# Kernel optimization log

Measured on AMD Instinct MI355X. Metric: run time of the kernel, lower is better.

## Reference

```python
import math
import jax, jax.numpy as jnp
from jax import lax
import numpy as np

D_MODEL = 1024
BATCH = 4
SEQ = 8192
DEPTH = 1
DEC_BATCH = 32
DEC_SEQ = 4
PAST_LEN = 16384

DN_HEADS = 4
DN_DK = 128
DN_DV = 128
CONV_W = 4
DN_CHUNK = 64
DN_QK = DN_HEADS * DN_DK
DN_V = DN_HEADS * DN_DV
CONV_DIM = 2 * DN_QK + DN_V
SW_GROUPS = ((128, 1), (512, 4), (2048, 16))
SW_HEADS = 4
SW_DH = 64
SW_W = SW_HEADS * SW_DH
SW_BLOCK = 128
IN_SIZES = (DN_QK, DN_QK, DN_V, DN_HEADS, DN_HEADS, DN_V) + (SW_W,) * (3 * len(SW_GROUPS))
IN_DIM = sum(IN_SIZES)
MIX_OUT = DN_V + SW_W
MEM_LEN = 256
MEM_HEADS = 4
MEM_DH = D_MODEL // MEM_HEADS
PEER_HEADS = 8
PEER_NKEYS = 128
PEER_N = PEER_NKEYS * PEER_NKEYS
PEER_DQ = 256
PEER_DHALF = PEER_DQ // 2
PEER_TOPK = 16
PEER_BLOCK = 128
NORM_EPS = 1e-6


F32 = jnp.float32


def rmsnorm(x, g):
    xf = x.astype(F32)
    y = xf * lax.rsqrt(jnp.mean(xf * xf, axis=-1, keepdims=True) + NORM_EPS)
    return (y * g.astype(F32)).astype(x.dtype)


def l2norm(x):
    xf = x.astype(F32)
    return xf * lax.rsqrt(jnp.sum(xf * xf, axis=-1, keepdims=True) + NORM_EPS)


def short_conv(x, buf, w):
    t = x.shape[1]
    xp = jnp.concatenate([buf.astype(x.dtype), x], axis=1)
    y = xp[:, 0:t] * w[0]
    for j in range(1, CONV_W):
        y = y + xp[:, j:j + t] * w[j]
    return jax.nn.silu(y), xp[:, t:]


def gated_delta_rule(q, k, v, g, beta, s0):
    bn, t, nh, dk = q.shape
    dv = v.shape[-1]
    c = DN_CHUNK
    pad = (-t) % c
    nc = (t + pad) // c

    def prep(a):
        a = jnp.pad(a, [(0, 0), (0, pad)] + [(0, 0)] * (a.ndim - 2))
        a = a.reshape((bn, nc, c) + a.shape[2:])
        return jnp.moveaxis(a, 3, 2)

    q, k, v, g, beta = prep(q), prep(k), prep(v), prep(g), prep(beta)
    gc = jnp.cumsum(g, axis=-1)
    idx = jnp.arange(c)
    causal = idx[:, None] >= idx[None, :]
    strict = idx[:, None] > idx[None, :]
    gam = jnp.exp(jnp.where(causal, gc[..., :, None] - gc[..., None, :], -jnp.inf))
    kb = k * beta[..., None]
    lmat = jnp.where(strict, jnp.einsum('bnhik,bnhjk->bnhij', kb, k) * gam, 0.0)
    eye = jnp.broadcast_to(jnp.eye(c, dtype=F32), lmat.shape)
    rhs = jnp.concatenate([v * beta[..., None], kb * jnp.exp(gc)[..., None]], axis=-1)
    sol = lax.linalg.triangular_solve(eye + lmat, rhs, left_side=True, lower=True, unit_diagonal=True)
    u0, wk = sol[..., :dv], sol[..., dv:]
    aqk = jnp.where(causal, jnp.einsum('bnhik,bnhjk->bnhij', q, k) * gam, 0.0)
    qg = q * jnp.exp(gc)[..., None]
    kd = k * jnp.exp(gc[..., -1:] - gc)[..., None]
    dlast = jnp.exp(gc[..., -1])

    def step(s, xs):
        u0_c, w_c, aqk_c, qg_c, kd_c, dl_c = xs
        u = u0_c - jnp.einsum('bhck,bhkv->bhcv', w_c, s)
        o = jnp.einsum('bhck,bhkv->bhcv', qg_c, s) + jnp.einsum('bhij,bhjv->bhiv', aqk_c, u)
        s = s * dl_c[..., None, None] + jnp.einsum('bhck,bhcv->bhkv', kd_c, u)
        return s, o

    xs = (jnp.moveaxis(u0, 1, 0), jnp.moveaxis(wk, 1, 0), jnp.moveaxis(aqk, 1, 0),
          jnp.moveaxis(qg, 1, 0), jnp.moveaxis(kd, 1, 0), jnp.moveaxis(dlast, 1, 0))
    s_fin, o = lax.scan(step, s0, xs)
    o = jnp.moveaxis(o, 0, 1)
    o = jnp.moveaxis(o, 2, 3).reshape(bn, nc * c, nh, dv)[:, :t]
    return o, s_fin


def deltanet_group(qa, ka, va, ag, bg, z, conv_buf, s0, conv_w, a_log, dt_bias, g_onorm):
    bn, t, _ = qa.shape
    act, conv_new = short_conv(jnp.concatenate([qa, ka, va], axis=-1), conv_buf, conv_w)
    q, k, v = jnp.split(act, [DN_QK, 2 * DN_QK], axis=-1)
    q = l2norm(q.reshape(bn, t, DN_HEADS, DN_DK)) * (DN_DK ** -0.5)
    k = l2norm(k.reshape(bn, t, DN_HEADS, DN_DK))
    v = v.reshape(bn, t, DN_HEADS, DN_DV).astype(F32)
    beta = jax.nn.sigmoid(bg.astype(F32))
    g = -jnp.exp(a_log.astype(F32)) * jax.nn.softplus(ag.astype(F32) + dt_bias.astype(F32))
    o, s_new = gated_delta_rule(q, k, v, g, beta, s0.astype(F32))
    o = rmsnorm(o, g_onorm) * jax.nn.silu(z.reshape(bn, t, DN_HEADS, DN_DV).astype(F32))
    return o.reshape(bn, t, DN_V).astype(qa.dtype), conv_new, s_new.astype(qa.dtype)


def dilated_prompt(q, k, v, window, dil):
    bn, t, nh, dh = q.shape
    ln = t // dil
    nb = -(-ln // SW_BLOCK)
    lp = nb * SW_BLOCK
    span = window // dil

    def sub(a):
        a = a.reshape(bn, ln, dil, nh, dh).transpose(0, 2, 1, 3, 4)
        a = jnp.pad(a, ((0, 0), (0, 0), (0, lp - ln), (0, 0), (0, 0)))
        return a.reshape(bn, dil, nb, SW_BLOCK, nh, dh)

    def band(a):
        prev = jnp.pad(a, ((0, 0), (0, 0), (1, 0), (0, 0), (0, 0), (0, 0)))[:, :, :-1]
        return jnp.concatenate([prev, a], axis=3)

    qs = sub(q)
    kk, vv = band(sub(k)), band(sub(v))
    s = jnp.einsum('brnqhc,brnkhc->brnhqk', qs, kk, preferred_element_type=F32) * (dh ** -0.5)
    qi = jnp.arange(SW_BLOCK)[:, None]
    ki = jnp.arange(2 * SW_BLOCK)[None, :]
    dist = SW_BLOCK + qi - ki
    kpos = (jnp.arange(nb)[:, None, None] - 1) * SW_BLOCK + ki[None]
    mask = (dist >= 0) & (dist <= span) & (kpos >= 0)
    s = jnp.where(mask[None, None, :, None], s, -jnp.inf)
    lse = jax.nn.logsumexp(s, axis=-1)
    p = jnp.exp(s - lse[..., None])
    o = jnp.einsum('brnhqk,brnkhc->brnqhc', p, vv.astype(F32))
    o = o.reshape(bn, dil, lp, nh, dh)[:, :, :ln].transpose(0, 2, 1, 3, 4).reshape(bn, t, nh, dh)
    lse = lse.transpose(0, 1, 2, 4, 3).reshape(bn, dil, lp, nh)[:, :, :ln]
    lse = lse.transpose(0, 2, 1, 3).reshape(bn, t, nh)
    return o, lse


def dilated_sample(q, k, v, buf, window, dil):
    bn, tn, nh, dh = q.shape
    wb = buf.shape[1]
    kc = jnp.concatenate([buf[:, :, 0].astype(k.dtype), k], axis=1)
    vc = jnp.concatenate([buf[:, :, 1].astype(v.dtype), v], axis=1)
    m = jnp.arange(window // dil + 1)
    j = wb + jnp.arange(tn)[:, None] - m[None, :] * dil
    valid = j >= 0
    jc = jnp.clip(j, 0)
    kg = kc[:, jc]
    vg = vc[:, jc]
    s = jnp.einsum('bthc,btmhc->bhtm', q, kg, preferred_element_type=F32) * (dh ** -0.5)
    s = jnp.where(valid[None, None], s, -jnp.inf)
    lse = jax.nn.logsumexp(s, axis=-1)
    p = jnp.exp(s - lse[..., None])
    o = jnp.einsum('bhtm,btmhc->bthc', p, vg.astype(F32))
    new_buf = jnp.stack([kc, vc], axis=2)[:, -min(window, wb + tn):]
    return o, lse.transpose(0, 2, 1), new_buf


def token_mixer(a, conv_buf, s0, wins, w_in, conv_w, a_log, dt_bias, g_onorm, w_out):
    bn, t, _ = a.shape
    proj = a @ w_in
    parts = jnp.split(proj, [int(o) for o in np.cumsum(IN_SIZES)[:-1]], axis=-1)
    qa, ka, va, ag, bg, z = parts[:6]
    sw = parts[6:]
    if conv_buf is None:
        conv_buf = jnp.zeros((bn, CONV_W - 1, CONV_DIM), a.dtype)
    if s0 is None:
        s0 = jnp.zeros((bn, DN_HEADS, DN_DK, DN_DV), F32)
    o_dn, conv_new, s_new = deltanet_group(qa, ka, va, ag, bg, z, conv_buf, s0,
                                           conv_w, a_log, dt_bias, g_onorm)
    outs, lses, wins_new = [], [], []
    for gi, (win, dil) in enumerate(SW_GROUPS):
        q, k, v = [p.reshape(bn, t, SW_HEADS, SW_DH) for p in sw[3 * gi:3 * gi + 3]]
        if wins is None:
            o, l = dilated_prompt(q, k, v, win, dil)
            nbuf = jnp.stack([k, v], axis=2)[:, -min(win, t):]
        else:
            o, l, nbuf = dilated_sample(q, k, v, wins[gi], win, dil)
        outs.append(o)
        lses.append(l)
        wins_new.append(nbuf)
    wgt = jax.nn.softmax(jnp.stack(lses, axis=0), axis=0)
    o_sw = jnp.sum(wgt[..., None] * jnp.stack(outs, axis=0), axis=0).reshape(bn, t, SW_W)
    y = jnp.concatenate([o_dn, o_sw.astype(a.dtype)], axis=-1) @ w_out
    return y, conv_new, s_new, wins_new


def memory_kv(mem, g_memkv, w_mkv):
    bn = mem.shape[0]
    return (rmsnorm(mem, g_memkv) @ w_mkv).reshape(bn, MEM_LEN, 2, MEM_HEADS, MEM_DH)


def mem_attend(c, kv, w_mq, w_mo):
    bn, t, _ = c.shape
    q = (c @ w_mq).reshape(bn, t, MEM_HEADS, MEM_DH)
    s = jnp.einsum('bthc,bmhc->bhtm', q, kv[:, :, 0], preferred_element_type=F32) * (MEM_DH ** -0.5)
    p = jax.nn.softmax(s, axis=-1)
    o = jnp.einsum('bhtm,bmhc->bthc', p, kv[:, :, 1].astype(F32))
    return o.reshape(bn, t, MEM_HEADS * MEM_DH).astype(c.dtype) @ w_mo


def peer(f, w_pq, sub_keys, expert_u, expert_v):
    bn, t, d = f.shape
    n = bn * t
    pad = (-n) % PEER_BLOCK
    flat = jnp.pad(f.reshape(n, d), ((0, pad), (0, 0))).reshape(-1, PEER_BLOCK, d)

    def block(xb):
        q = (xb @ w_pq).reshape(PEER_BLOCK, PEER_HEADS, 2, PEER_DHALF)
        s = jnp.einsum('thpc,hpnc->thpn', q, sub_keys, preferred_element_type=F32)
        sv, si = lax.top_k(s, PEER_TOPK)
        cand = sv[:, :, 0, :, None] + sv[:, :, 1, None, :]
        cv, ci = lax.top_k(cand.reshape(PEER_BLOCK, PEER_HEADS, PEER_TOPK * PEER_TOPK), PEER_TOPK)
        i1 = jnp.take_along_axis(si[:, :, 0], ci // PEER_TOPK, axis=-1)
        i2 = jnp.take_along_axis(si[:, :, 1], ci % PEER_TOPK, axis=-1)
        eid = i1 * PEER_NKEYS + i2
        gate = jax.nn.softmax(cv, axis=-1)
        hid = jax.nn.gelu(jnp.einsum('thkd,td->thk', expert_u[eid], xb, preferred_element_type=F32))
        out = jnp.einsum('thk,thkd->td', gate * hid, expert_v[eid].astype(F32))
        return out.astype(f.dtype)

    out = lax.map(block, flat)
    return out.reshape(-1, d)[:n].reshape(bn, t, d)


def layer(h, conv_buf, s0, wins, kv, g_mix, w_in, conv_w, a_log, dt_bias, g_onorm, w_out,
          g_memq, w_mq, w_mo, g_ffn, w_pq, sub_keys, expert_u, expert_v):
    mix, conv_new, s_new, wins_new = token_mixer(rmsnorm(h, g_mix), conv_buf, s0, wins, w_in,
                                                 conv_w, a_log, dt_bias, g_onorm, w_out)
    h = h + mix
    h = h + mem_attend(rmsnorm(h, g_memq), kv, w_mq, w_mo)
    h = h + peer(rmsnorm(h, g_ffn), w_pq, sub_keys, expert_u, expert_v)
    return h, conv_new, s_new, wins_new


def setup_inputs(seed: int = 0) -> dict:
    key = jax.random.key(seed)
    ks = iter(jax.random.split(key, 40))

    def nrm(shape, scale):
        return jax.random.normal(next(ks), shape, F32) * scale

    def gain(shape):
# ... rest of the reference not shown
```

## Files before the change

### kernel.hip

```cpp
#include <hip/hip_runtime.h>
#include <hip/hip_cooperative_groups.h>
#include <cstdio>
namespace cg = cooperative_groups;

typedef unsigned short u16;
typedef __attribute__((ext_vector_type(8))) short bf16x8;
typedef __attribute__((ext_vector_type(4))) float f32x4;
typedef __attribute__((ext_vector_type(2))) __bf16 bf2_t;

#define DI __device__ __forceinline__
#define MFMA(a, b, c) __builtin_amdgcn_mfma_f32_16x16x32_bf16((a), (b), (c), 0, 0, 0)

constexpr int MP = 32768, MS = 128, MT = 32896;
constexpr int NP = 4352;
constexpr int SEQ = 8192;
constexpr float EPS = 1e-6f;
constexpr size_t DN_ITEM = 73728;

constexpr size_t O_YP = 0, O_YS = 33554432, O_PDELTA = 33685504, O_PCONV = 33947648, O_PW1 = 33966080,
                 O_PW2 = 34228224, O_PW3 = 35276800, O_PMEM = 39471104, O_SDELTA = 41568256, O_SCONV = 43665408,
                 O_SW1 = 43812864, O_SW2 = 45910016, O_SW3 = 54298624;

struct Params {
  const float *x_prompt, *x_sample, *state_delta, *state_conv, *cw1, *cw2, *cw3, *cache_mem, *mem_prompt;
  const float *g_mix, *w_in, *conv_w, *a_log, *dt_bias, *g_onorm, *w_out, *g_memq, *g_memkv, *w_mq, *w_mkv, *w_mo;
  const float *g_ffn, *w_pq, *sub_keys, *expert_u, *expert_v, *g_final;
  float* out;
  u16 *WtIn, *WtOut, *WtMq, *WtMkv, *WtMo, *WtPq, *subkb, *Amem;
  unsigned char* E8;
  float* rs;
  float *gb, *ssq1, *ssq2, *dl;
  u16 *Kb, *VTf;
  u16* proj;
  float *h1, *h2;
  u16* pq;
  char* dnops;
  u16 *A0, *A1, *qb, *attn, *A2;
  int* eid;
  float* gate;
  u16 *vT, *osw, *odn, *Amix;
  float* lse;
};

#define AS1 __attribute__((address_space(1)))
template <typename T> DI T* G(T* q) { return q; }
typedef const bf16x8 AS1* gb8p;
typedef const u16 AS1* gu16p;
typedef __attribute__((ext_vector_type(4))) unsigned u32x4;
DI u16 f2bf(float x) { unsigned u = __float_as_uint(x); u += 0x7fffu + ((u >> 16) & 1u); return (u16)(u >> 16); }
DI float bf2f(u16 h) { return __uint_as_float(((unsigned)h) << 16); }
DI unsigned pack2(float a, float b) { return (unsigned)f2bf(a) | ((unsigned)f2bf(b) << 16); }
DI float bflo(unsigned d) { return __uint_as_float(d << 16); }
DI float bfhi(unsigned d) { return __uint_as_float(d & 0xffff0000u); }
DI bf16x8 pack8(f32x4 a, f32x4 b) {
  uint4 r; r.x = pack2(a[0], a[1]); r.y = pack2(a[2], a[3]); r.z = pack2(b[0], b[1]); r.w = pack2(b[2], b[3]);
  return __builtin_bit_cast(bf16x8, r);
}
DI float wave_sum(float v) {
#pragma unroll
  for (int o = 32; o > 0; o >>= 1) v += __shfl_xor(v, o);
  return v;
}
DI float wave_max(float v) {
#pragma unroll
  for (int o = 32; o > 0; o >>= 1) v = fmaxf(v, __shfl_xor(v, o));
  return v;
}
DI float siluf(float x) { return x / (1.f + __expf(-x)); }
DI float geluf(float x) { return 0.5f * x * (1.f + tanhf(0.7978845608028654f * (x + 0.044715f * x * x * x))); }
DI int permk(int kg, int j) { return (j < 4) ? (kg * 4 + j) : (16 + kg * 4 + (j - 4)); }
DI void cvt8(const float* __restrict__ s, u16* __restrict__ d) {
  float4 a = *(const float4*)s, b = *(const float4*)(s + 4);
  uint4 r; r.x = pack2(a.x, a.y); r.y = pack2(a.z, a.w); r.z = pack2(b.x, b.y); r.w = pack2(b.z, b.w);
  *(uint4*)d = r;
}
DI unsigned ordf(float f) { unsigned u = __float_as_uint(f); return (u & 0x80000000u) ? ~u : (u | 0x80000000u); }
DI float unordf(unsigned k) { unsigned u = (k & 0x80000000u) ? (k & 0x7fffffffu) : ~k; return __uint_as_float(u); }
DI unsigned umax(unsigned a, unsigned b) { return a > b ? a : b; }
template <typename T> DI T sel4(int L, T a, T b, T c, T d) { return L == 0 ? a : (L == 1 ? b : (L == 2 ? c : d)); }

#define AS3 __attribute__((address_space(3)))
template <int MODE, int K>
DI void gemm_tile(const Params& p, const u16* __restrict__ A, int lda, const u16* __restrict__ Bt, int tm, int tn,
                          char* smem) {
  const int tid = threadIdx.x, lane = tid & 63, w = tid >> 6;
  const int wm = w >> 1, wn = w & 1, r = lane & 15, kg = lane >> 4;
  f32x4 acc[4][4];
#pragma unroll
  for (int i = 0; i < 4; ++i)
#pragma unroll
    for (int j = 0; j < 4; ++j) acc[i][j] = (f32x4){0.f, 0.f, 0.f, 0.f};
  const int lr = lane >> 2, lkg = (lane & 3) ^ (lane >> 4);
  gu16p gA[4], gB[4];
#pragma unroll
  for (int i = 0; i < 4; ++i) {
    const int sub = w * 4 + i, mt = sub >> 1, ks = sub & 1;
    gA[i] = (gu16p)A + (size_t)(tm * 128 + mt * 16 + lr) * lda + ks * 32 + lkg * 8;
    gB[i] = (gu16p)Bt + (size_t)(tn * 128 + mt * 16 + lr) * K + ks * 32 + lkg * 8;
  }
  const int frag_off = r * 64 + ((kg ^ (r >> 2)) * 16);
  __syncthreads();
#pragma unroll
  for (int i = 0; i < 4; ++i) {
    __builtin_amdgcn_global_load_lds((const unsigned AS1*)(gA[i]), (unsigned AS3*)(smem + (w * 4 + i) * 1024), 16, 0, 0);
    __builtin_amdgcn_global_load_lds((const unsigned AS1*)(gB[i]), (unsigned AS3*)(smem + 16384 + (w * 4 + i) * 1024), 16, 0, 0);
  }
#pragma unroll 2
  for (int k = 0; k < K / 64; ++k) {
    __syncthreads();
    if (k + 1 < K / 64) {
      char* st = smem + ((k + 1) & 1) * 32768;
#pragma unroll
      for (int i = 0; i < 4; ++i) {
        __builtin_amdgcn_global_load_lds((const unsigned AS1*)(gA[i] + (k + 1) * 64), (unsigned AS3*)(st + (w * 4 + i) * 1024), 16, 0, 0);
        __builtin_amdgcn_global_load_lds((const unsigned AS1*)(gB[i] + (k + 1) * 64), (unsigned AS3*)(st + 16384 + (w * 4 + i) * 1024), 16, 0, 0);
      }
    }
    const char* sa = smem + (k & 1) * 32768;
    const char* sb = sa + 16384;
#pragma unroll
    for (int ks = 0; ks < 2; ++ks) {
      bf16x8 af[4], bfr[4];
#pragma unroll
      for (int i = 0; i < 4; ++i) {
        af[i] = *(const bf16x8*)(sa + ((wm * 4 + i) * 2 + ks) * 1024 + frag_off);
        bfr[i] = *(const bf16x8*)(sb + ((wn * 4 + i) * 2 + ks) * 1024 + frag_off);
      }
#pragma unroll
      for (int mt = 0; mt < 4; ++mt)
#pragma unroll
        for (int nt = 0; nt < 4; ++nt) acc[mt][nt] = MFMA(bfr[nt], af[mt], acc[mt][nt]);
    }
  }
#pragma unroll
  for (int mt = 0; mt < 4; ++mt) {
    const int row = tm * 128 + wm * 64 + mt * 16 + r;
    float rs = 1.f, ssq = 0.f;
    if (MODE == 3) rs = rsqrtf(p.ssq1[row] * (1.f / 1024.f) + EPS);
    if (MODE == 5) rs = rsqrtf(p.ssq2[row] * (1.f / 1024.f) + EPS);
#pragma unroll
    for (int nt = 0; nt < 4; ++nt) {
      const int col = tn * 128 + wn * 64 + nt * 16 + kg * 4;
      f32x4 v = acc[mt][nt];
      if (MODE == 0) {
        uint2 o; o.x = pack2(v[0], v[1]); o.y = pack2(v[2], v[3]);
        *(uint2*)&p.proj[(size_t)row * NP + col] = o;
      } else if (MODE == 1) {
        *(float4*)&p.out[O_PMEM + (size_t)row * 2048 + col] = make_float4(v[0], v[1], v[2], v[3]);
      } else if (MODE == 2 || MODE == 4) {
        float4 rsd;
        const float* gn;
        if (MODE == 2) {
          rsd = (row < MP) ? *(const float4*)&p.x_prompt[(size_t)row * 1024 + col] : *(const float4*)&p.x_sample[(size_t)(row - MP) * 1024 + col];
          gn = p.g_memq;
        } else {
          rsd = *(const float4*)&p.h1[(size_t)row * 1024 + col];
          gn = p.g_ffn;
        }
        float4 h = make_float4(rsd.x + v[0], rsd.y + v[1], rsd.z + v[2], rsd.w + v[3]);
        float4 g4 = *(const float4*)&gn[col];
        ssq += h.x * h.x + h.y * h.y + h.z * h.z + h.w * h.w;
        uint2 o; o.x = pack2(h.x * g4.x, h.y * g4.y); o.y = pack2(h.z * g4.z, h.w * g4.w);
        if (MODE == 2) { *(float4*)&p.h1[(size_t)row * 1024 + col] = h; *(uint2*)&p.A1[(size_t)row * 1024 + col] = o; }
        else { *(float4*)&p.h2[(size_t)row * 1024 + col] = h; *(uint2*)&p.A2[(size_t)row * 1024 + col] = o; }
      } else if (MODE == 3) {
        uint2 o; o.x = pack2(v[0] * rs, v[1] * rs); o.y = pack2(v[2] * rs, v[3] * rs);
        *(uint2*)&p.qb[(size_t)row * 1024 + col] = o;
      } else {
        uint2 o; o.x = pack2(v[0] * rs, v[1] * rs); o.y = pack2(v[2] * rs, v[3] * rs);
        *(uint2*)&p.pq[(size_t)row * 2048 + col] = o;
      }
    }
    if (MODE == 2 || MODE == 4) {
      ssq += __shfl_xor(ssq, 16);
      ssq += __shfl_xor(ssq, 32);
      if (kg == 0) atomicAdd((MODE == 2) ? &p.ssq1[row] : &p.ssq2[row], ssq);
    }
  }
}

DI bool xcd_tile(int it, int nM, int nN, int& tm, int& tn) {
  const int per = gridDim.x >> 3;
  const int xcd = blockIdx.x & 7, li = blockIdx.x >> 3;
  const int i = (it * 8 + xcd) * per + li;
  if (i >= nM * nN) return false;
  const int panel = i / (8 * nN), within = i - panel * 8 * nN;
  const int rows = (nM - panel * 8) < 8 ? (nM - panel * 8) : 8;
  tn = within / rows;
  tm = panel * 8 + (within - tn * rows);
  return true;
}

DI void tr_tile(const float* __restrict__ W, int ldw, int nsrc0, u16* __restrict__ Wt, int K, int k0, int n0, float* tile) {
  const int tid = threadIdx.x;
  const int n = tid & 63, kq = tid >> 6;
  __syncthreads();
#pragma unroll
  for (int i = 0; i < 16; ++i) { int kk = kq + 4 * i; tile[kk * 65 + n] = W[(size_t)(k0 + kk) * ldw + nsrc0 + n]; }
  __syncthreads();
  const int nn = tid >> 2, ks = (tid & 3) * 16;
  unsigned o[8];
#pragma unroll
  for (int i = 0; i < 8; ++i) o[i] = pack2(tile[(ks + 2 * i) * 65 + nn], tile[(ks + 2 * i + 1) * 65 + nn]);
  u16* d = Wt + (size_t)(n0 + nn) * K + k0 + ks;
  *(uint4*)d = make_uint4(o[0], o[1], o[2], o[3]);
  *(uint4*)(d + 8) = make_uint4(o[4], o[5], o[6], o[7]);
}

DI void phase0(const Params& p, char* smem) {
  const int tid = threadIdx.x, lane = tid & 63, w = tid >> 6;
  const size_t gtid = (size_t)blockIdx.x * 256 + tid, gsz = (size_t)gridDim.x * 256;
  {
    const float* eu = p.expert_u;
    const float* ev = p.expert_v;
    unsigned char* e8 = p.E8;
    float* rsp = p.rs;
    const int sub = lane & 15, rq = lane >> 4;
    for (int er0 = (blockIdx.x * 4 + w) * 4; er0 < 32768; er0 += gridDim.x * 16) {
      const int er = er0 + rq;
      const float* src = (er < 16384) ? (eu + (size_t)er * 1024) : (ev + (size_t)(er - 16384) * 1024);
      float4 v[16];
      float am = 0.f;
#pragma unroll
      for (int i = 0; i < 16; ++i) {
        v[i] = *(const float4*)&src[(i >> 2) * 256 + sub * 16 + (i & 3) * 4];
        am = fmaxf(am, fmaxf(fmaxf(fabsf(v[i].x), fabsf(v[i].y)), fmaxf(fabsf(v[i].z), fabsf(v[i].w))));
      }
      am = fmaxf(am, __shfl_xor(am, 1)); am = fmaxf(am, __shfl_xor(am, 2));
      am = fmaxf(am, __shfl_xor(am, 4)); am = fmaxf(am, __shfl_xor(am, 8));
      const float sc = (am > 0.f) ? 224.f / am : 1.f;
#pragma unroll
      for (int c = 0; c < 4; ++c) {
        int o[4];
#pragma unroll
        for (int i = 0; i < 4; ++i) {
          const float4 t4 = v[c * 4 + i];
          int t = __builtin_amdgcn_cvt_pk_fp8_f32(t4.x * sc, t4.y * sc, 0, false);
          o[i] = __builtin_amdgcn_cvt_pk_fp8_f32(t4.z * sc, t4.w * sc, t, true);
        }
        *(uint4*)&e8[(size_t)er * 1024 + c * 256 + sub * 16] = make_uint4((unsigned)o[0], (unsigned)o[1], (unsigned)o[2], (unsigned)o[3]);
      }
      if (sub == 0) rsp[er] = (am > 0.f) ? am * (1.f / 224.f) : 1.f;
    }
  }
  for (size_t i = gtid; i < 262144 / 8; i += gsz) cvt8(p.sub_keys + i * 8, p.subkb + i * 8);
  for (size_t i = gtid; i < MT; i += gsz) { p.ssq1[i] = 0.f; p.ssq2[i] = 0.f; }
  float* wl = (float*)smem;
  __syncthreads();
  for (int i = tid; i < 2048; i += 256) {
    const int k = i >> 1, hf = i & 1;
    float4 t = *(const float4*)&p.w_in[(size_t)k * 4360 + 1536 + hf * 4];
    wl[(hf * 4 + 0) * 1024 + k] = t.x; wl[(hf * 4 + 1) * 1024 + k] = t.y; wl[(hf * 4 + 2) * 1024 + k] = t.z; wl[(hf * 4 + 3) * 1024 + k] = t.w;
  }
  __syncthreads();
  const float* xpp = p.x_prompt;
  const float* xsp = p.x_sample;
  const float* mpp = p.mem_prompt;
  const float* gmx = p.g_mix;
  const float* gmk = p.g_memkv;
  u16* a0p = p.A0;
  u16* amp = p.Amem;
  {
    const int sub = lane & 15, rq = lane >> 4;
    for (int row0 = (blockIdx.x * 4 + w) * 4; row0 < MT + 1024; row0 += gridDim.x * 16) {
      const int row = row0 + rq;
      const float* src; const float* g; u16* dst;
      if (row < MP) { src = xpp + (size_t)row * 1024; g = gmx; dst = a0p + (size_t)row * 1024; }
      else if (row < MT) { src = xsp + (size_t)(row - MP) * 1024; g = gmx; dst = a0p + (size_t)row * 1024; }
      else { src = mpp + (size_t)(row - MT) * 1024; g = gmk; dst = amp + (size_t)(row - MT) * 1024; }
      float4 v[16];
      float ss = 0.f;
#pragma unroll
      for (int i = 0; i < 16; ++i) { v[i] = *(const float4*)&src[i * 64 + sub * 4]; ss += v[i].x * v[i].x + v[i].y * v[i].y + v[i].z * v[i].z + v[i].w * v[i].w; }
      ss += __shfl_xor(ss, 1); ss += __shfl_xor(ss, 2); ss += __shfl_xor(ss, 4); ss += __shfl_xor(ss, 8);
      const float rs = rsqrtf(ss * (1.f / 1024.f) + EPS);
      float d8[8] = {0.f, 0.f, 0.f, 0.f, 0.f, 0.f, 0.f, 0.f};
#pragma unroll
      for (int i = 0; i < 16; ++i) {
        float4 g4 = *(const float4*)&g[i * 64 + sub * 4];
        float y[4] = {v[i].x * rs * g4.x, v[i].y * rs * g4.y, v[i].z * rs * g4.z, v[i].w * rs * g4.w};
        uint2 o; o.x = pack2(y[0], y[1]); o.y = pack2(y[2], y[3]);
        *(uint2*)&dst[i * 64 + sub * 4] = o;
        if (row < MT) {
#pragma unroll
          for (int j = 0; j < 8; ++j) {
            float4 wv = *(const float4*)&wl[j * 1024 + i * 64 + sub * 4];
            d8[j] += y[0] * wv.x + y[1] * wv.y + y[2] * wv.z + y[3] * wv.w;
          }
        }
      }
      if (row < MT) {
#pragma unroll
        for (int j = 0; j < 8; ++j) {
          d8[j] += __shfl_xor(d8[j], 1); d8[j] += __shfl_xor(d8[j], 2); d8[j] += __shfl_xor(d8[j], 4); d8[j] += __shfl_xor(d8[j], 8);
        }
        if (sub < 4) {
          float ag = sel4(sub, d8[0], d8[1], d8[2], d8[3]);
          float bg = sel4(sub, d8[4], d8[5], d8[6], d8[7]);
          float xs = ag + p.dt_bias[sub];
          float sp = (xs > 20.f) ? xs : log1pf(expf(xs));
          p.gb[(size_t)row * 8 + sub] = -expf(p.a_log[sub]) * sp;
          p.gb[(size_t)row * 8 + 4 + sub] = 1.f / (1.f + expf(-bg));
        }
      }
    }
  }
  __syncthreads();
  float* tile = (float*)smem;
  for (int j = blockIdx.x; j < 2816; j += gridDim.x) {
    int t = j;
    if (t < 1088) { int kt = t / 68, nt = t % 68; int n0 = nt * 64; tr_tile(p.w_in, 4360, n0 + (n0 >= 1536 ? 8 : 0), p.WtIn, 1024, kt * 64, n0, tile); continue; }
    t -= 1088;
    if (t < 192) { int kt = t / 16, nt = t % 16; tr_tile(p.w_out, 1024, nt * 64, p.WtOut, 768, kt * 64, nt * 64, tile); continue; }
    t -= 192;
    if (t < 256) { int kt = t / 16, nt = t % 16; tr_tile(p.w_mq, 1024, nt * 64, p.WtMq, 1024, kt * 64, nt * 64, tile); continue; }
    t -= 256;
    if (t < 512) { int kt = t / 32, nt = t % 32; tr_tile(p.w_mkv, 2048, nt * 64, p.WtMkv, 1024, kt * 64, nt * 64, tile); continue; }
    t -= 512;
    if (t < 256) { int kt = t / 16, nt = t % 16; tr_tile(p.w_mo, 1024, nt * 64, p.WtMo, 1024, kt * 64, nt * 64, tile); continue; }
    t -= 256;
    { int kt = t / 32, nt = t % 32; tr_tile(p.w_pq, 2048, nt * 64, p.WtPq, 1024, kt * 64, nt * 64, tile); }
  }
}

DI void dn_prep(const Params& p, int item, char* smem) {
  u16* qs = (u16*)smem;
  u16* ksm = qs + 64 * 136;
  float* sL = (float*)(ksm + 64 * 136);
  float* sgc = sL + 64 * 64;
  float* sbeta = sgc + 64;
  u16* sU = (u16*)sL;
  u16* sW = qs;
  const int tid = threadIdx.x, lane = tid & 63, w = tid >> 6, r = lane & 15, kg = lane >> 4;
// ... 935 lines not shown
  float ss = 0.f;
#pragma unroll
  for (int i = 0; i < 4; ++i) {
    float4 t = *(const float4*)&hr[i * 4];
    hv[4 * i] = t.x + out[4 * i]; hv[4 * i + 1] = t.y + out[4 * i + 1]; hv[4 * i + 2] = t.z + out[4 * i + 2]; hv[4 * i + 3] = t.w + out[4 * i + 3];
    ss += hv[4 * i] * hv[4 * i] + hv[4 * i + 1] * hv[4 * i + 1] + hv[4 * i + 2] * hv[4 * i + 2] + hv[4 * i + 3] * hv[4 * i + 3];
  }
  ss = wave_sum(ss);
  const float rsn = rsqrtf(ss * (1.f / 1024.f) + EPS);
  float* y = ((row < MP) ? (G(p.out) + O_YP + (size_t)row * 1024) : (G(p.out) + O_YS + (size_t)(row - MP) * 1024)) + lane * 16;
#pragma unroll
  for (int i = 0; i < 4; ++i) {
    float4 g4 = *(const float4*)&p.g_final[lane * 16 + i * 4];
    *(float4*)&y[i * 4] = make_float4(hv[4 * i] * rsn * g4.x, hv[4 * i + 1] * rsn * g4.y, hv[4 * i + 2] * rsn * g4.z, hv[4 * i + 3] * rsn * g4.w);
  }
}

DI void peer_u_wave(const Params& p, int row, float* wl  ) {
  const int lane = __builtin_amdgcn_mbcnt_hi(-1, __builtin_amdgcn_mbcnt_lo(-1, 0));
  float xf[16];
  {
    const u32x4 x0 = *(const u32x4 AS1*)((const u16 AS1*)p.A2 + (size_t)row * 1024 + lane * 16);
    const u32x4 x1 = *(const u32x4 AS1*)((const u16 AS1*)p.A2 + (size_t)row * 1024 + lane * 16 + 8);
    xf[0] = bflo(x0[0]); xf[1] = bfhi(x0[0]); xf[2] = bflo(x0[1]); xf[3] = bfhi(x0[1]);
    xf[4] = bflo(x0[2]); xf[5] = bfhi(x0[2]); xf[6] = bflo(x0[3]); xf[7] = bfhi(x0[3]);
    xf[8] = bflo(x1[0]); xf[9] = bfhi(x1[0]); xf[10] = bflo(x1[1]); xf[11] = bfhi(x1[1]);
    xf[12] = bflo(x1[2]); xf[13] = bfhi(x1[2]); xf[14] = bflo(x1[3]); xf[15] = bfhi(x1[3]);
  }
  const float r2 = rsqrtf(((const float AS1*)p.ssq2)[row] * (1.f / 1024.f) + EPS);
  const unsigned char AS1* EU8 = (const unsigned char AS1*)p.E8;
  const float AS1* rsp = (const float AS1*)p.rs;
#pragma unroll 1
  for (int bt = 0; bt < 2; ++bt) {
    const int eidv = ((const int AS1*)p.eid)[(size_t)row * 128 + bt * 64 + lane];
    const float gv = ((const float AS1*)p.gate)[(size_t)row * 128 + bt * 64 + lane];
    const float rsu = rsp[eidv], rsv = rsp[16384 + eidv];
    float part[64];
#pragma unroll
    for (int e = 0; e < 64; ++e) {
      const int id = __builtin_amdgcn_readlane(eidv, e);
      const u32x4 u = *(const u32x4 AS1*)(EU8 + (size_t)id * 1024 + lane * 16);
      part[e] = dot16_fp8(u, xf, 0.f);
    }
#pragma unroll
    for (int off = 32; off > 0; off >>= 1) {
      const bool up = (lane & off) != 0;
#pragma unroll
      for (int i = 0; i < off; ++i) {
        const float a = part[i], bq = part[i + off];
        const float send = up ? a : bq, keep = up ? bq : a;
        part[i] = keep + __shfl_xor(send, off);
      }
    }
    wl[bt * 64 + lane] = gv * geluf(part[0] * r2 * rsu) * rsv;
  }
}

DI void peer_v_group(const Params& p, int gw, int nw, int g, const float* wlw  ) {
  const int lane = __builtin_amdgcn_mbcnt_hi(-1, __builtin_amdgcn_mbcnt_lo(-1, 0));
  const unsigned char AS1* EV8 = (const unsigned char AS1*)p.E8 + (size_t)16384 * 1024;
  float out[4][16];
  int e0[4], e1[4];
  float w0[4], w1[4];
  bool valid[4];
#pragma unroll
  for (int ts = 0; ts < 4; ++ts) {
    const int k = g * 4 + ts;
    const int row = gw + k * nw;
    valid[ts] = row < MT;
#pragma unroll
    for (int i = 0; i < 16; ++i) out[ts][i] = 0.f;
    e0[ts] = 0x7fffffff; e1[ts] = 0x7fffffff; w0[ts] = 0.f; w1[ts] = 0.f;
    if (valid[ts]) {
      e0[ts] = ((const int AS1*)p.eid)[(size_t)row * 128 + lane];
      e1[ts] = ((const int AS1*)p.eid)[(size_t)row * 128 + 64 + lane];
      w0[ts] = wlw[k * 128 + lane];
      w1[ts] = wlw[k * 128 + 64 + lane];
    }
  }
#pragma unroll 1
  for (int r = 0; r < 8; ++r) {
#pragma unroll
    for (int ts = 0; ts < 4; ++ts) {
      unsigned long long m0 = __ballot((e0[ts] >> 11) == r);
      unsigned long long m1 = __ballot((e1[ts] >> 11) == r);
      while ((m0 | m1) != 0ull) {
        u32x4 v[8];
        float we[8];
#pragma unroll
        for (int k = 0; k < 8; ++k) {
          we[k] = 0.f;
          v[k] = (u32x4){0u, 0u, 0u, 0u};
          if ((m0 | m1) != 0ull) {
            int l, id;
            if (m0 != 0ull) {
              l = __builtin_ctzll(m0); m0 &= m0 - 1ull;
              id = __builtin_amdgcn_readlane(e0[ts], l);
              we[k] = __int_as_float(__builtin_amdgcn_readlane(__float_as_int(w0[ts]), l));
            } else {
              l = __builtin_ctzll(m1); m1 &= m1 - 1ull;
              id = __builtin_amdgcn_readlane(e1[ts], l);
              we[k] = __int_as_float(__builtin_amdgcn_readlane(__float_as_int(w1[ts]), l));
            }
            v[k] = *(const u32x4 AS1*)(EV8 + (size_t)id * 1024 + lane * 16);
          }
        }
#pragma unroll
        for (int k = 0; k < 8; ++k) axpy16_fp8(out[ts], we[k], v[k]);
      }
    }
  }
#pragma unroll
  for (int ts = 0; ts < 4; ++ts) {
    if (!valid[ts]) continue;
    const int row = gw + (g * 4 + ts) * nw;
    const float AS1* hr = (const float AS1*)p.h2 + (size_t)row * 1024 + lane * 16;
    float hv[16];
    float ss = 0.f;
#pragma unroll
    for (int i = 0; i < 4; ++i) {
      f32x4 t = *(const f32x4 AS1*)&hr[i * 4];
      hv[4 * i] = t[0] + out[ts][4 * i]; hv[4 * i + 1] = t[1] + out[ts][4 * i + 1]; hv[4 * i + 2] = t[2] + out[ts][4 * i + 2]; hv[4 * i + 3] = t[3] + out[ts][4 * i + 3];
      ss += hv[4 * i] * hv[4 * i] + hv[4 * i + 1] * hv[4 * i + 1] + hv[4 * i + 2] * hv[4 * i + 2] + hv[4 * i + 3] * hv[4 * i + 3];
    }
    ss = wave_sum(ss);
    const float rsn = rsqrtf(ss * (1.f / 1024.f) + EPS);
    float AS1* y = ((row < MP) ? ((float AS1*)p.out + O_YP + (size_t)row * 1024) : ((float AS1*)p.out + O_YS + (size_t)(row - MP) * 1024)) + lane * 16;
#pragma unroll
    for (int i = 0; i < 4; ++i) {
      f32x4 g4 = *(const f32x4 AS1*)&((const float AS1*)p.g_final)[lane * 16 + i * 4];
      f32x4 o;
      o[0] = hv[4 * i] * rsn * g4[0]; o[1] = hv[4 * i + 1] * rsn * g4[1]; o[2] = hv[4 * i + 2] * rsn * g4[2]; o[3] = hv[4 * i + 3] * rsn * g4[3];
      *(f32x4 AS1*)&y[i * 4] = o;
    }
  }
}

__global__ void __launch_bounds__(256, 2) mega(Params pk) {
  __shared__ __attribute__((aligned(16))) char smem[65536];
  __shared__ Params sp;
  cg::grid_group grid = cg::this_grid();
  const int w = threadIdx.x >> 6;
  if (threadIdx.x == 0) sp = pk;
  __syncthreads();
  const Params& p = sp;
#ifndef DBL
#define DBL -1
#endif
#define REP(ph) for (int rp_ = 0; rp_ < ((DBL == (ph)) ? 2 : 1); ++rp_)
  REP(0) { phase0(p, smem); if (DBL == 0) grid.sync(); }
  grid.sync();
  REP(1) {
    int tm, tn;
    for (int it = 0; it * (int)gridDim.x < 257 * 34; ++it)
      if (xcd_tile(it, 257, 34, tm, tn)) gemm_tile<0, 1024>(p, p.A0, 1024, p.WtIn, tm, tn, smem);
    for (int u = blockIdx.x; u < 128; u += gridDim.x) gemm_tile<1, 1024>(p, p.Amem, 1024, p.WtMkv, u / 16, u % 16, smem);
  }
  grid.sync();
  REP(2) { phase2(p, smem); if (DBL == 2) grid.sync(); }
  grid.sync();
  REP(3) { phase3(p, smem); if (DBL == 3) grid.sync(); }
  grid.sync();
  REP(4) phase4(p);
  grid.sync();
  { int tm, tn; for (int it = 0; it * (int)gridDim.x < 257 * 8; ++it) if (xcd_tile(it, 257, 8, tm, tn)) gemm_tile<2, 768>(p, p.Amix, 768, p.WtOut, tm, tn, smem); }
  grid.sync();
  REP(6) { int tm, tn; for (int it = 0; it * (int)gridDim.x < 257 * 8; ++it) if (xcd_tile(it, 257, 8, tm, tn)) gemm_tile<3, 1024>(p, p.A1, 1024, p.WtMq, tm, tn, smem); }
  sample_state_copy(p);
  grid.sync();
  REP(7) phase7(p, smem);
  grid.sync();
  { int tm, tn; for (int it = 0; it * (int)gridDim.x < 257 * 8; ++it) if (xcd_tile(it, 257, 8, tm, tn)) gemm_tile<4, 1024>(p, p.attn, 1024, p.WtMo, tm, tn, smem); }
  grid.sync();
  REP(9) { int tm, tn; for (int it = 0; it * (int)gridDim.x < 257 * 16; ++it) if (xcd_tile(it, 257, 16, tm, tn)) gemm_tile<5, 1024>(p, p.A2, 1024, p.WtPq, tm, tn, smem); }
  grid.sync();
  REP(10) {
    unsigned* lds = (unsigned*)smem + w * 512;
    for (int it = blockIdx.x * 4 + w; it < 2056 * 8; it += gridDim.x * 4) peer_topk_wave(p, it, lds);
  }
  grid.sync();
  REP(11) {
    const int gw = blockIdx.x * 4 + w, nw = gridDim.x * 4;
    float* wlw = (float*)smem + w * (17 * 128);
    __syncthreads();
    for (int k = 0; gw + k * nw < MT && k < 17; ++k) peer_u_wave(p, gw + k * nw, wlw + k * 128);
    __builtin_amdgcn_s_waitcnt(0xc07f);
    __builtin_amdgcn_wave_barrier();
    for (int g = 0; (g * 4) * nw + gw < MT && g < 5; ++g) peer_v_group(p, gw, nw, g, wlw);
  }
}

extern "C" void kernel_launch(void* const* d_in, const int* in_sizes, int n_in, void* d_out, int out_size, void* d_ws, size_t ws_size,
                              hipStream_t stream) {
  static int grid_blocks = 0;
  if (!grid_blocks) {
    int dev = 0, cus = 0, per_cu = 0;
    (void)hipGetDevice(&dev);
    (void)hipDeviceGetAttribute(&cus, hipDeviceAttributeMultiprocessorCount, dev);
    (void)hipOccupancyMaxActiveBlocksPerMultiprocessor(&per_cu, mega, 256, 0);
    if (per_cu > 2) per_cu = 2;
    if (per_cu < 1) per_cu = 1;
    grid_blocks = cus * per_cu;
  }
  Params p{};
  const float* const* in = (const float* const*)d_in;
  p.x_prompt = in[0]; p.x_sample = in[1]; p.state_delta = in[2]; p.state_conv = in[3]; p.cw1 = in[4]; p.cw2 = in[5]; p.cw3 = in[6];
  p.cache_mem = in[7]; p.mem_prompt = in[8]; p.g_mix = in[9]; p.w_in = in[10]; p.conv_w = in[11]; p.a_log = in[12]; p.dt_bias = in[13];
  p.g_onorm = in[14]; p.w_out = in[15]; p.g_memq = in[16]; p.g_memkv = in[17]; p.w_mq = in[18]; p.w_mkv = in[19]; p.w_mo = in[20];
  p.g_ffn = in[21]; p.w_pq = in[22]; p.sub_keys = in[23]; p.expert_u = in[24]; p.expert_v = in[25]; p.g_final = in[26];
  p.out = (float*)d_out;
  char* ws = (char*)d_ws;
  size_t off = 0;
  auto take = [&](size_t bytes) { char* r = ws + off; off += (bytes + 255) & ~(size_t)255; return r; };
  p.WtIn = (u16*)take((size_t)NP * 1024 * 2);
  p.WtOut = (u16*)take((size_t)1024 * 768 * 2);
  p.WtMq = (u16*)take((size_t)1024 * 1024 * 2);
  p.WtMkv = (u16*)take((size_t)2048 * 1024 * 2);
  p.WtMo = (u16*)take((size_t)1024 * 1024 * 2);
  p.WtPq = (u16*)take((size_t)2048 * 1024 * 2);
  p.subkb = (u16*)take((size_t)262144 * 2);
  p.E8 = (unsigned char*)take((size_t)32768 * 1024);
  p.rs = (float*)take((size_t)32768 * 4);
  p.Amem = (u16*)take((size_t)1024 * 1024 * 2);
  p.gb = (float*)take((size_t)MT * 8 * 4);
  p.ssq1 = (float*)take((size_t)MT * 4);
  p.ssq2 = (float*)take((size_t)MT * 4);
  p.dl = (float*)take(2048 * 4);
  p.Kb = (u16*)take((size_t)16 * 65536 * 2);
  p.VTf = (u16*)take((size_t)16 * 65536 * 2);
  char* regA = take((size_t)MT * NP * 2);
  char* regB = take((size_t)2048 * DN_ITEM);
  p.proj = (u16*)regA;
  p.h1 = (float*)regA;
  p.h2 = (float*)(regA + (size_t)MT * 1024 * 4);
  p.pq = (u16*)regA;
  p.dnops = regB;
  p.A0 = (u16*)regB;
  p.A1 = (u16*)regB;
  p.qb = (u16*)(regB + (size_t)MT * 1024 * 2);
  p.attn = (u16*)regB;
  p.A2 = (u16*)(regB + (size_t)MT * 1024 * 2);
  p.eid = (int*)regB;
  p.gate = (float*)(regB + (size_t)MT * 128 * 4);
  char* ob = (char*)d_out;
  p.vT = (u16*)ob;
  p.osw = (u16*)(ob + (size_t)3 * MP * 256 * 2);
  p.lse = (float*)(ob + (size_t)3 * MP * 256 * 2 + (size_t)3 * MT * 256 * 2);
  char* sb = ob + O_SW3 * 4;
  p.odn = (u16*)sb;
  p.Amix = (u16*)(sb + (size_t)MT * 512 * 2);
  if (off > ws_size) { fprintf(stderr, "workspace too small: need %zu have %zu\n", off, ws_size); return; }
  void* args[] = {&p};
  hipError_t e = hipLaunchCooperativeKernel((void*)mega, dim3(grid_blocks), dim3(256), args, 0, stream);
  if (e != hipSuccess) fprintf(stderr, "coop launch failed: %s (grid %d)\n", hipGetErrorString(e), grid_blocks);
}
```

Before: 4.056 ms.

## Use 256x128 GEMM tiles with K-step 32 for input and PEER query projections

Rewrites the generic GEMM tile to cover 256 rows by 128 columns with a 32-wide K step, doubling per-wave accumulators to 8x4 MFMA tiles. It is applied to the input projection, memory KV and PEER query GEMMs, while the previous 128x128 version is kept as a separate function for the output, memory-query and memory-out GEMMs. The aim is more reuse of the B operand per loaded tile and fewer tile iterations on the largest GEMMs. The trade-offs are higher register pressure, more barriers per K and a partially empty last M tile, which is handled by a row-bound skip.

Result: no change. 3.990 ms (-1.6%).

```diff
diff --git a/kernel.hip b/kernel.hip
--- a/kernel.hip
+++ b/kernel.hip
@@ -85,56 +85,53 @@
                           char* smem) {
   const int tid = threadIdx.x, lane = tid & 63, w = tid >> 6;
   const int wm = w >> 1, wn = w & 1, r = lane & 15, kg = lane >> 4;
-  f32x4 acc[4][4];
-#pragma unroll
-  for (int i = 0; i < 4; ++i)
+  f32x4 acc[8][4];
+#pragma unroll
+  for (int i = 0; i < 8; ++i)
 #pragma unroll
     for (int j = 0; j < 4; ++j) acc[i][j] = (f32x4){0.f, 0.f, 0.f, 0.f};
   const int lr = lane >> 2, lkg = (lane & 3) ^ (lane >> 4);
-  gu16p gA[4], gB[4];
-#pragma unroll
-  for (int i = 0; i < 4; ++i) {
-    const int sub = w * 4 + i, mt = sub >> 1, ks = sub & 1;
-    gA[i] = (gu16p)A + (size_t)(tm * 128 + mt * 16 + lr) * lda + ks * 32 + lkg * 8;
-    gB[i] = (gu16p)Bt + (size_t)(tn * 128 + mt * 16 + lr) * K + ks * 32 + lkg * 8;
-  }
+  gu16p gA[4], gB[2];
+#pragma unroll
+  for (int i = 0; i < 4; ++i) gA[i] = (gu16p)A + (size_t)(tm * 256 + (w * 4 + i) * 16 + lr) * lda + lkg * 8;
+#pragma unroll
+  for (int i = 0; i < 2; ++i) gB[i] = (gu16p)Bt + (size_t)(tn * 128 + (w * 2 + i) * 16 + lr) * K + lkg * 8;
   const int frag_off = r * 64 + ((kg ^ (r >> 2)) * 16);
   __syncthreads();
 #pragma unroll
-  for (int i = 0; i < 4; ++i) {
+  for (int i = 0; i < 4; ++i)
     __builtin_amdgcn_global_load_lds((const unsigned AS1*)(gA[i]), (unsigned AS3*)(smem + (w * 4 + i) * 1024), 16, 0, 0);
-    __builtin_amdgcn_global_load_lds((const unsigned AS1*)(gB[i]), (unsigned AS3*)(smem + 16384 + (w * 4 + i) * 1024), 16, 0, 0);
-  }
+#pragma unroll
+  for (int i = 0; i < 2; ++i)
+    __builtin_amdgcn_global_load_lds((const unsigned AS1*)(gB[i]), (unsigned AS3*)(smem + 16384 + (w * 2 + i) * 1024), 16, 0, 0);
 #pragma unroll 2
-  for (int k = 0; k < K / 64; ++k) {
+  for (int k = 0; k < K / 32; ++k) {
     __syncthreads();
-    if (k + 1 < K / 64) {
-      char* st = smem + ((k + 1) & 1) * 32768;
-#pragma unroll
-      for (int i = 0; i < 4; ++i) {
-        __builtin_amdgcn_global_load_lds((const unsigned AS1*)(gA[i] + (k + 1) * 64), (unsigned AS3*)(st + (w * 4 + i) * 1024), 16, 0, 0);
-        __builtin_amdgcn_global_load_lds((const unsigned AS1*)(gB[i] + (k + 1) * 64), (unsigned AS3*)(st + 16384 + (w * 4 + i) * 1024), 16, 0, 0);
-      }
-    }
-    const char* sa = smem + (k & 1) * 32768;
+    if (k + 1 < K / 32) {
+      char* st = smem + ((k + 1) & 1) * 24576;
+#pragma unroll
+      for (int i = 0; i < 4; ++i)
+        __builtin_amdgcn_global_load_lds((const unsigned AS1*)(gA[i] + (k + 1) * 32), (unsigned AS3*)(st + (w * 4 + i) * 1024), 16, 0, 0);
+#pragma unroll
+      for (int i = 0; i < 2; ++i)
+        __builtin_amdgcn_global_load_lds((const unsigned AS1*)(gB[i] + (k + 1) * 32), (unsigned AS3*)(st + 16384 + (w * 2 + i) * 1024), 16, 0, 0);
+    }
+    const char* sa = smem + (k & 1) * 24576;
     const char* sb = sa + 16384;
-#pragma unroll
-    for (int ks = 0; ks < 2; ++ks) {
-      bf16x8 af[4], bfr[4];
-#pragma unroll
-      for (int i = 0; i < 4; ++i) {
-        af[i] = *(const bf16x8*)(sa + ((wm * 4 + i) * 2 + ks) * 1024 + frag_off);
-        bfr[i] = *(const bf16x8*)(sb + ((wn * 4 + i) * 2 + ks) * 1024 + frag_off);
-      }
-#pragma unroll
-      for (int mt = 0; mt < 4; ++mt)
-#pragma unroll
-        for (int nt = 0; nt < 4; ++nt) acc[mt][nt] = MFMA(bfr[nt], af[mt], acc[mt][nt]);
-    }
-  }
-#pragma unroll
-  for (int mt = 0; mt < 4; ++mt) {
-    const int row = tm * 128 + wm * 64 + mt * 16 + r;
+    bf16x8 af[8], bfr[4];
+#pragma unroll
+    for (int i = 0; i < 8; ++i) af[i] = *(const bf16x8*)(sa + (wm * 8 + i) * 1024 + frag_off);
+#pragma unroll
+    for (int i = 0; i < 4; ++i) bfr[i] = *(const bf16x8*)(sb + (wn * 4 + i) * 1024 + frag_off);
+#pragma unroll
+    for (int mt = 0; mt < 8; ++mt)
+#pragma unroll
+      for (int nt = 0; nt < 4; ++nt) acc[mt][nt] = MFMA(bfr[nt], af[mt], acc[mt][nt]);
+  }
+#pragma unroll
+  for (int mt = 0; mt < 8; ++mt) {
+    const int row = tm * 256 + wm * 128 + mt * 16 + r;
+    if (tm * 256 + wm * 128 + mt * 16 >= ((MODE == 1) ? 1024 : MT)) continue;
     float rs = 1.f, ssq = 0.f;
     if (MODE == 3) rs = rsqrtf(p.ssq1[row] * (1.f / 1024.f) + EPS);
     if (MODE == 5) rs = rsqrtf(p.ssq2[row] * (1.f / 1024.f) + EPS);
@@ -179,6 +176,105 @@
   }
 }
 
+template <int MODE, int K>
+DI void gemm_tile128(const Params& p, const u16* __restrict__ A, int lda, const u16* __restrict__ Bt, int tm, int tn,
+                          char* smem) {
+  const int tid = threadIdx.x, lane = tid & 63, w = tid >> 6;
+  const int wm = w >> 1, wn = w & 1, r = lane & 15, kg = lane >> 4;
+  f32x4 acc[4][4];
+#pragma unroll
+  for (int i = 0; i < 4; ++i)
+#pragma unroll
+    for (int j = 0; j < 4; ++j) acc[i][j] = (f32x4){0.f, 0.f, 0.f, 0.f};
+  const int lr = lane >> 2, lkg = (lane & 3) ^ (lane >> 4);
+  gu16p gA[4], gB[4];
+#pragma unroll
+  for (int i = 0; i < 4; ++i) {
+    const int sub = w * 4 + i, mt = sub >> 1, ks = sub & 1;
+    gA[i] = (gu16p)A + (size_t)(tm * 128 + mt * 16 + lr) * lda + ks * 32 + lkg * 8;
+    gB[i] = (gu16p)Bt + (size_t)(tn * 128 + mt * 16 + lr) * K + ks * 32 + lkg * 8;
+  }
+  const int frag_off = r * 64 + ((kg ^ (r >> 2)) * 16);
+  __syncthreads();
+#pragma unroll
+  for (int i = 0; i < 4; ++i) {
+    __builtin_amdgcn_global_load_lds((const unsigned AS1*)(gA[i]), (unsigned AS3*)(smem + (w * 4 + i) * 1024), 16, 0, 0);
+    __builtin_amdgcn_global_load_lds((const unsigned AS1*)(gB[i]), (unsigned AS3*)(smem + 16384 + (w * 4 + i) * 1024), 16, 0, 0);
+  }
+#pragma unroll 2
+  for (int k = 0; k < K / 64; ++k) {
+    __syncthreads();
+    if (k + 1 < K / 64) {
+      char* st = smem + ((k + 1) & 1) * 32768;
+#pragma unroll
+      for (int i = 0; i < 4; ++i) {
+        __builtin_amdgcn_global_load_lds((const unsigned AS1*)(gA[i] + (k + 1) * 64), (unsigned AS3*)(st + (w * 4 + i) * 1024), 16, 0, 0);
+        __builtin_amdgcn_global_load_lds((const unsigned AS1*)(gB[i] + (k + 1) * 64), (unsigned AS3*)(st + 16384 + (w * 4 + i) * 1024), 16, 0, 0);
+      }
+    }
+    const char* sa = smem + (k & 1) * 32768;
+    const char* sb = sa + 16384;
+#pragma unroll
+    for (int ks = 0; ks < 2; ++ks) {
+      bf16x8 af[4], bfr[4];
+#pragma unroll
+      for (int i = 0; i < 4; ++i) {
+        af[i] = *(const bf16x8*)(sa + ((wm * 4 + i) * 2 + ks) * 1024 + frag_off);
+        bfr[i] = *(const bf16x8*)(sb + ((wn * 4 + i) * 2 + ks) * 1024 + frag_off);
+      }
+#pragma unroll
+      for (int mt = 0; mt < 4; ++mt)
+#pragma unroll
+        for (int nt = 0; nt < 4; ++nt) acc[mt][nt] = MFMA(bfr[nt], af[mt], acc[mt][nt]);
+    }
+  }
+#pragma unroll
+  for (int mt = 0; mt < 4; ++mt) {
+    const int row = tm * 128 + wm * 64 + mt * 16 + r;
+    float rs = 1.f, ssq = 0.f;
+    if (MODE == 3) rs = rsqrtf(p.ssq1[row] * (1.f / 1024.f) + EPS);
+    if (MODE == 5) rs = rsqrtf(p.ssq2[row] * (1.f / 1024.f) + EPS);
+#pragma unroll
+    for (int nt = 0; nt < 4; ++nt) {
+      const int col = tn * 128 + wn * 64 + nt * 16 + kg * 4;
+      f32x4 v = acc[mt][nt];
+      if (MODE == 0) {
+        uint2 o; o.x = pack2(v[0], v[1]); o.y = pack2(v[2], v[3]);
+        *(uint2*)&p.proj[(size_t)row * NP + col] = o;
+      } else if (MODE == 1) {
+        *(float4*)&p.out[O_PMEM + (size_t)row * 2048 + col] = make_float4(v[0], v[1], v[2], v[3]);
+      } else if (MODE == 2 || MODE == 4) {
+        float4 rsd;
+        const float* gn;
+        if (MODE == 2) {
+          rsd = (row < MP) ? *(const float4*)&p.x_prompt[(size_t)row * 1024 + col] : *(const float4*)&p.x_sample[(size_t)(row - MP) * 1024 + col];
+          gn = p.g_memq;
+        } else {
+          rsd = *(const float4*)&p.h1[(size_t)row * 1024 + col];
+          gn = p.g_ffn;
+        }
+        float4 h = make_float4(rsd.x + v[0], rsd.y + v[1], rsd.z + v[2], rsd.w + v[3]);
+        float4 g4 = *(const float4*)&gn[col];
+        ssq += h.x * h.x + h.y * h.y + h.z * h.z + h.w * h.w;
+        uint2 o; o.x = pack2(h.x * g4.x, h.y * g4.y); o.y = pack2(h.z * g4.z, h.w * g4.w);
+        if (MODE == 2) { *(float4*)&p.h1[(size_t)row * 1024 + col] = h; *(uint2*)&p.A1[(size_t)row * 1024 + col] = o; }
+        else { *(float4*)&p.h2[(size_t)row * 1024 + col] = h; *(uint2*)&p.A2[(size_t)row * 1024 + col] = o; }
+      } else if (MODE == 3) {
+        uint2 o; o.x = pack2(v[0] * rs, v[1] * rs); o.y = pack2(v[2] * rs, v[3] * rs);
+        *(uint2*)&p.qb[(size_t)row * 1024 + col] = o;
+      } else {
+        uint2 o; o.x = pack2(v[0] * rs, v[1] * rs); o.y = pack2(v[2] * rs, v[3] * rs);
+        *(uint2*)&p.pq[(size_t)row * 2048 + col] = o;
+      }
+    }
+    if (MODE == 2 || MODE == 4) {
+      ssq += __shfl_xor(ssq, 16);
+      ssq += __shfl_xor(ssq, 32);
+      if (kg == 0) atomicAdd((MODE == 2) ? &p.ssq1[row] : &p.ssq2[row], ssq);
+    }
+  }
+}
+
 DI bool xcd_tile(int it, int nM, int nN, int& tm, int& tn) {
   const int per = gridDim.x >> 3;
   const int xcd = blockIdx.x & 7, li = blockIdx.x >> 3;
@@ -1420,9 +1516,9 @@
   grid.sync();
   REP(1) {
     int tm, tn;
-    for (int it = 0; it * (int)gridDim.x < 257 * 34; ++it)
-      if (xcd_tile(it, 257, 34, tm, tn)) gemm_tile<0, 1024>(p, p.A0, 1024, p.WtIn, tm, tn, smem);
-    for (int u = blockIdx.x; u < 128; u += gridDim.x) gemm_tile<1, 1024>(p, p.Amem, 1024, p.WtMkv, u / 16, u % 16, smem);
+    for (int it = 0; it * (int)gridDim.x < 129 * 34; ++it)
+      if (xcd_tile(it, 129, 34, tm, tn)) gemm_tile<0, 1024>(p, p.A0, 1024, p.WtIn, tm, tn, smem);
+    for (int u = blockIdx.x; u < 64; u += gridDim.x) gemm_tile<1, 1024>(p, p.Amem, 1024, p.WtMkv, u / 16, u % 16, smem);
   }
   grid.sync();
   REP(2) { phase2(p, smem); if (DBL == 2) grid.sync(); }
@@ -1431,16 +1527,16 @@
   grid.sync();
   REP(4) phase4(p);
   grid.sync();
-  { int tm, tn; for (int it = 0; it * (int)gridDim.x < 257 * 8; ++it) if (xcd_tile(it, 257, 8, tm, tn)) gemm_tile<2, 768>(p, p.Amix, 768, p.WtOut, tm, tn, smem); }
+  { int tm, tn; for (int it = 0; it * (int)gridDim.x < 257 * 8; ++it) if (xcd_tile(it, 257, 8, tm, tn)) gemm_tile128<2, 768>(p, p.Amix, 768, p.WtOut, tm, tn, smem); }
   grid.sync();
-  REP(6) { int tm, tn; for (int it = 0; it * (int)gridDim.x < 257 * 8; ++it) if (xcd_tile(it, 257, 8, tm, tn)) gemm_tile<3, 1024>(p, p.A1, 1024, p.WtMq, tm, tn, smem); }
+  REP(6) { int tm, tn; for (int it = 0; it * (int)gridDim.x < 257 * 8; ++it) if (xcd_tile(it, 257, 8, tm, tn)) gemm_tile128<3, 1024>(p, p.A1, 1024, p.WtMq, tm, tn, smem); }
   sample_state_copy(p);
   grid.sync();
   REP(7) phase7(p, smem);
   grid.sync();
-  { int tm, tn; for (int it = 0; it * (int)gridDim.x < 257 * 8; ++it) if (xcd_tile(it, 257, 8, tm, tn)) gemm_tile<4, 1024>(p, p.attn, 1024, p.WtMo, tm, tn, smem); }
+  { int tm, tn; for (int it = 0; it * (int)gridDim.x < 257 * 8; ++it) if (xcd_tile(it, 257, 8, tm, tn)) gemm_tile128<4, 1024>(p, p.attn, 1024, p.WtMo, tm, tn, smem); }
   grid.sync();
-  REP(9) { int tm, tn; for (int it = 0; it * (int)gridDim.x < 257 * 16; ++it) if (xcd_tile(it, 257, 16, tm, tn)) gemm_tile<5, 1024>(p, p.A2, 1024, p.WtPq, tm, tn, smem); }
+  REP(9) { int tm, tn; for (int it = 0; it * (int)gridDim.x < 129 * 16; ++it) if (xcd_tile(it, 129, 16, tm, tn)) gemm_tile<5, 1024>(p, p.A2, 1024, p.WtPq, tm, tn, smem); }
   grid.sync();
   REP(10) {
     unsigned* lds = (unsigned*)smem + w * 512;
```
